# Optimization experiments

Hardware: AMD Instinct MI355X
Metric: run time of the kernel (lower is better)

## Reference

```python
"""One streaming inference step of a 2-layer YOCO-style hybrid encoder trunk.

Layer pattern (DEPTH layers): the first DEPTH//2 layers use an HGRN2 gated linear
recurrence (state expansion, output gate); the remaining layers use differential
attention (NoPE, block-causal chunk mask) that all read ONE shared K/V computed from
the residual stream after the last HGRN2 layer (including its MLP). Every layer has a
squared-ReLU MLP; every sub-layer uses sandwich RMSNorm (pre-norm on input, post-norm
on output, post-norm output added to the residual).

Inputs:
  x_prompt   (BATCH, SEQ, D_MODEL)          first SEQ frames of BATCH new streams
  x_sample   (DEC_BATCH, DEC_SEQ, D_MODEL)  next frames of DEC_BATCH running streams
  cache_k    (DEC_BATCH, PAST_LEN, DA_HEADS, 2, DA_HEAD_DIM)  shared diff-attn keys (k1,k2)
  cache_v    (DEC_BATCH, PAST_LEN, DA_HEADS, DA_V_DIM)        shared diff-attn values
  state_hgrn (N_A_LAYERS, DEC_BATCH, HG_HEADS, HG_K, HG_V)    HGRN2 recurrent states
  + weights (see setup_inputs)

Returns tuple:
  y_prompt          (BATCH, SEQ, D_MODEL)
  y_sample          (DEC_BATCH, DEC_SEQ, D_MODEL)
  k_prompt          (BATCH, SEQ, DA_HEADS, 2, DA_HEAD_DIM)       new K rows, prompt group
  v_prompt          (BATCH, SEQ, DA_HEADS, DA_V_DIM)             new V rows, prompt group
  state_hgrn_prompt (N_A_LAYERS, BATCH, HG_HEADS, HG_K, HG_V)    final HGRN2 states
  k_sample          (DEC_BATCH, DEC_SEQ, DA_HEADS, 2, DA_HEAD_DIM) new K rows, sample group
  v_sample          (DEC_BATCH, DEC_SEQ, DA_HEADS, DA_V_DIM)      new V rows, sample group
  state_hgrn_sample (N_A_LAYERS, DEC_BATCH, HG_HEADS, HG_K, HG_V) updated HGRN2 states
"""
import math
import jax, jax.numpy as jnp
from jax import lax

D_MODEL = 1024
BATCH = 8
SEQ = 8192
DEPTH = 2
DEC_BATCH = 16
DEC_SEQ = 16
PAST_LEN = 1024

CHUNK = 64
N_A_LAYERS = DEPTH // 2
N_B_LAYERS = DEPTH - N_A_LAYERS
HG_EXPAND = 128
HG_HEADS = D_MODEL // HG_EXPAND
HG_K = HG_EXPAND
HG_V = D_MODEL // HG_HEADS
DA_HEADS = 8
DA_HEAD_DIM = D_MODEL // (2 * DA_HEADS)
DA_V_DIM = 2 * DA_HEAD_DIM
D_FF = 4 * D_MODEL
Q_BLOCK = 128
NORM_EPS = 1e-6
LAMBDA_STD = 0.1


def _rmsnorm(x, g):
    x32 = x.astype(jnp.float32)
    y = x32 * lax.rsqrt(jnp.mean(jnp.square(x32), axis=-1, keepdims=True) + NORM_EPS)
    return (y * g.astype(jnp.float32)).astype(x.dtype)


def _sqrelu_mlp(x, w_up, w_down):
    return jnp.square(jax.nn.relu(x @ w_up)) @ w_down


def _gla_chunk_step(S, xs):
    q, k, v, g = xs
    C = q.shape[1]
    b = jnp.cumsum(g, axis=1)
    causal = jnp.tril(jnp.ones((C, C), dtype=bool))
    diff = b[:, :, None] - b[:, None, :]
    decay = jnp.exp(jnp.where(causal[None, :, :, None, None], diff, -jnp.inf))
    a = jnp.einsum('bthk,bshk,btshk->bhts', q, k, decay)
    o = jnp.einsum('bhts,bshv->bthv', a, v) + jnp.einsum('bthk,bhkv->bthv', q * jnp.exp(b), S)
    b_last = b[:, -1]
    S_new = jnp.exp(b_last)[..., None] * S + jnp.einsum(
        'bshk,bshv->bhkv', k * jnp.exp(b_last[:, None] - b), v)
    return S_new, o


def _hgrn2(a, s0, w_in, lb, onorm_g, w_o, is_prompt):
    B, T, _ = a.shape
    q, f, i, g = jnp.split(a @ w_in, 4, axis=-1)
    fg = lb + (1.0 - lb) * jax.nn.sigmoid(f.astype(jnp.float32))
    shp = (B, T, HG_HEADS, HG_K)
    qh = jax.nn.silu(q.astype(jnp.float32)).reshape(shp)
    kh = (1.0 - fg).reshape(shp)
    gh = jnp.log(fg).reshape(shp)
    vh = i.astype(jnp.float32).reshape(B, T, HG_HEADS, HG_V)
    S0 = s0.astype(jnp.float32)
    if is_prompt:
        nc = T // CHUNK
        def to_chunks(z):
            return z.reshape((B, nc, CHUNK) + z.shape[2:]).swapaxes(0, 1)
        S_new, o = lax.scan(_gla_chunk_step, S0, (to_chunks(qh), to_chunks(kh), to_chunks(vh), to_chunks(gh)))
        o = o.swapaxes(0, 1).reshape(B, T, HG_HEADS, HG_V)
    else:
        S_new, o = _gla_chunk_step(S0, (qh, kh, vh, gh))
    gate = jax.nn.silu(g.astype(jnp.float32)).reshape(B, T, HG_HEADS, HG_V)
    o = _rmsnorm(o, onorm_g.reshape(HG_HEADS, HG_V)) * gate
    return o.reshape(B, T, D_MODEL).astype(a.dtype) @ w_o, S_new


def _chunk_mask(qpos, kpos):
    return (kpos[None, :] // CHUNK) <= (qpos[:, None] // CHUNK)


def _diff_core(q, k, v, mask, lam):
    s = jnp.einsum('bqhcd,bkhcd->bhcqk', q, k).astype(jnp.float32) * (DA_HEAD_DIM ** -0.5)
    s = jnp.where(mask, s, -jnp.inf)
    p = jax.nn.softmax(s, axis=-1)
    w = p[:, :, 0] - lam * p[:, :, 1]
    return jnp.einsum('bhqk,bkhe->bqhe', w.astype(v.dtype), v)


def _diff_attn(a, k_new, v_new, past_k, past_v, w_q, lam_p, subln_g, w_o, layer_idx):
    B, T, _ = a.shape
    q = (a @ w_q).reshape(B, T, DA_HEADS, 2, DA_HEAD_DIM)
    lam_init = 0.8 - 0.6 * math.exp(-0.3 * layer_idx)
    lp = lam_p.astype(jnp.float32)
    lam = jnp.exp(jnp.sum(lp[0] * lp[1])) - jnp.exp(jnp.sum(lp[2] * lp[3])) + lam_init
    if past_k is None:
        nb = T // Q_BLOCK
        qb = q.reshape(B, nb, Q_BLOCK, DA_HEADS, 2, DA_HEAD_DIM).swapaxes(0, 1)
        kpos = jnp.arange(T)
        def blk(args):
            qi, start = args
            qpos = start + jnp.arange(Q_BLOCK)
            return _diff_core(qi, k_new, v_new, _chunk_mask(qpos, kpos), lam)
        o = lax.map(blk, (qb, jnp.arange(nb) * Q_BLOCK))
        o = o.swapaxes(0, 1).reshape(B, T, DA_HEADS, DA_V_DIM)
    else:
        P = past_k.shape[1]
        k = jnp.concatenate([past_k.astype(k_new.dtype), k_new], axis=1)
        v = jnp.concatenate([past_v.astype(v_new.dtype), v_new], axis=1)
        mask = _chunk_mask(P + jnp.arange(T), jnp.arange(P + T))
        o = _diff_core(q, k, v, mask, lam)
    o = _rmsnorm(o, subln_g) * (1.0 - lam_init)
    return o.reshape(B, T, D_MODEL) @ w_o


def _trunk(x, hg_state0, past_k, past_v, norm_g, w_hgrn_in, hgrn_lb_logits, hgrn_onorm_g,
           w_hgrn_out, kv_norm_g, w_kv, w_dq, diff_lambda, diff_subln_g, w_do, w_up, w_down):
    is_prompt = past_k is None
    B, T, _ = x.shape
    lb_all = jnp.cumsum(jax.nn.softmax(hgrn_lb_logits.astype(jnp.float32), axis=0), axis=0)
    h = x
    new_states = []
    k_new = None
    v_new = None
    for l in range(DEPTH):
        a = _rmsnorm(h, norm_g[l, 0])
        if l < N_A_LAYERS:
            m, s_new = _hgrn2(a, hg_state0[l], w_hgrn_in[l], lb_all[l], hgrn_onorm_g[l],
                              w_hgrn_out[l], is_prompt)
            new_states.append(s_new.astype(hg_state0.dtype))
        else:
            j = l - N_A_LAYERS
            if j == 0:
                kv = _rmsnorm(h, kv_norm_g) @ w_kv
                k_new = kv[..., :D_MODEL].reshape(B, T, DA_HEADS, 2, DA_HEAD_DIM)
                v_new = kv[..., D_MODEL:].reshape(B, T, DA_HEADS, DA_V_DIM)
            m = _diff_attn(a, k_new, v_new, past_k, past_v, w_dq[j], diff_lambda[j],
                           diff_subln_g[j], w_do[j], l)
        h = h + _rmsnorm(m, norm_g[l, 1])
        f = _sqrelu_mlp(_rmsnorm(h, norm_g[l, 2]), w_up[l], w_down[l])
        h = h + _rmsnorm(f, norm_g[l, 3])
    return h, k_new, v_new, jnp.stack(new_states)


def setup_inputs(seed: int = 0) -> dict:
    key = jax.random.key(seed)
    ks = jax.random.split(key, 20)
    f32 = jnp.float32
    def w(k, shape, fan_in):
        return jax.random.normal(k, shape, f32) * (fan_in ** -0.5)
    def gain(k, shape):
        return 1.0 + 0.01 * jax.random.normal(k, shape, f32)
    return {
        'x_prompt': jax.random.normal(ks[0], (BATCH, SEQ, D_MODEL), f32),
        'x_sample': jax.random.normal(ks[1], (DEC_BATCH, DEC_SEQ, D_MODEL), f32),
        'cache_k': jax.random.normal(ks[2], (DEC_BATCH, PAST_LEN, DA_HEADS, 2, DA_HEAD_DIM), f32),
        'cache_v': jax.random.normal(ks[3], (DEC_BATCH, PAST_LEN, DA_HEADS, DA_V_DIM), f32),
        'state_hgrn': 0.5 * jax.random.normal(ks[4], (N_A_LAYERS, DEC_BATCH, HG_HEADS, HG_K, HG_V), f32),
        'norm_g': gain(ks[5], (DEPTH, 4, D_MODEL)),
        'w_hgrn_in': w(ks[6], (N_A_LAYERS, D_MODEL, 4 * D_MODEL), D_MODEL),
        'hgrn_lb_logits': 0.1 * jax.random.normal(ks[7], (N_A_LAYERS + 1, D_MODEL), f32),
        'hgrn_onorm_g': gain(ks[8], (N_A_LAYERS, D_MODEL)),
        'w_hgrn_out': w(ks[9], (N_A_LAYERS, D_MODEL, D_MODEL), D_MODEL),
        'kv_norm_g': gain(ks[10], (D_MODEL,)),
        'w_kv': w(ks[11], (D_MODEL, 2 * D_MODEL), D_MODEL),
        'w_dq': w(ks[12], (N_B_LAYERS, D_MODEL, D_MODEL), D_MODEL),
        'diff_lambda': LAMBDA_STD * jax.random.normal(ks[13], (N_B_LAYERS, 4, DA_HEAD_DIM), f32),
        'diff_subln_g': gain(ks[14], (N_B_LAYERS, DA_V_DIM)),
        'w_do': w(ks[15], (N_B_LAYERS, D_MODEL, D_MODEL), D_MODEL),
        'w_up': w(ks[16], (DEPTH, D_MODEL, D_FF), D_MODEL),
        'w_down': w(ks[17], (DEPTH, D_FF, D_MODEL), D_FF),
    }


def reference(x_prompt, x_sample, cache_k, cache_v, state_hgrn, norm_g, w_hgrn_in, hgrn_lb_logits,
              hgrn_onorm_g, w_hgrn_out, kv_norm_g, w_kv, w_dq, diff_lambda, diff_subln_g, w_do,
              w_up, w_down):
    s0 = jnp.zeros((N_A_LAYERS, x_prompt.shape[0], HG_HEADS, HG_K, HG_V), x_prompt.dtype)
    y_prompt, k_prompt, v_prompt, st_prompt = _trunk(
        x_prompt, s0, None, None, norm_g, w_hgrn_in, hgrn_lb_logits, hgrn_onorm_g, w_hgrn_out,
        kv_norm_g, w_kv, w_dq, diff_lambda, diff_subln_g, w_do, w_up, w_down)
    y_sample, k_sample, v_sample, st_sample = _trunk(
        x_sample, state_hgrn, cache_k, cache_v, norm_g, w_hgrn_in, hgrn_lb_logits, hgrn_onorm_g,
        w_hgrn_out, kv_norm_g, w_kv, w_dq, diff_lambda, diff_subln_g, w_do, w_up, w_down)
    return (y_prompt, y_sample, k_prompt, v_prompt, st_prompt, k_sample, v_sample, st_sample)
```

## Files before the change

kernel.hip:

```cpp
#include <hip/hip_runtime.h>
#include <cstdio>
#include <cstdint>
namespace pg8 {
#define PG8_LAS __attribute__((address_space(3)))
typedef unsigned short bf16_t;
typedef short bf16x8 __attribute__((ext_vector_type(8)));
typedef float f32x4 __attribute__((ext_vector_type(4)));
typedef unsigned u32x4 __attribute__((ext_vector_type(4)));
constexpr int BM = 256, BK = 64, HALF = 128, HTB = HALF * BK * 2  , STAGE_BYTES = 8 * HTB, NXCD = 8, WGM = 8;

__host__ __device__ __forceinline__ int lds_byte(int r, int c) { const int st = (r >> 4) * 2 + (c >> 5), rr = r & 15, cc = c & 31, ob = rr * 64 + cc * 2; return st * 1024 + (ob ^ (((ob >> 9) & 1) << 5)); }
__host__ __device__ __forceinline__ void stage_rc(int b, int& R, int& C) { const int st = b / 1024, sb = b % 1024, swz = sb ^ (((sb >> 9) & 1) << 5); R = (st >> 1) * 16 + swz / 64; C = (st & 1) * 32 + (swz % 64) / 2; }
__host__ __device__ __forceinline__ int perm32(int rho) { const int n = rho >> 4, i = rho & 15; return 8 * (i >> 2) + 4 * n + (i & 3); }

struct Unit { int pm, pn; };
struct Gemm { const bf16_t* A; const bf16_t* Bt; int M, N, K; };

struct StaticOrder {
    int nM, nN, nwg, G, c, spl, nfull, ntk;
    __host__ __device__ __forceinline__ void init(int M, int N, int G_, int c_, int K = 0, int spl_ = 1) { nM = M / BM; nN = N / BM; G = G_; c = c_; spl = spl_; ntk = K / BK;
        if (spl > 1) { nM -= 1; nfull = nM * nN; nwg = nfull + nN * spl; } else { nfull = nwg = nM * nN; } }
    __host__ __device__ __forceinline__ bool next(int i, Unit& u) const {
        const long L = (long)i * G + c; if (L >= nwg) return false;
        if (L >= nfull) { const int j = (int)(L - nfull); u.pm = nM; u.pn = (j % nN) | ((j / nN + 1) << 8); return true; }
// ... 520 lines not shown
    o1.x = pk2(v[2].x * r, v[2].y * r); o1.y = pk2(v[2].z * r, v[2].w * r); o1.z = pk2(v[3].x * r, v[3].y * r); o1.w = pk2(v[3].z * r, v[3].w * r);
    *(v4u*)(orow + 8 * lane) = o0; *(v4u*)(orow + 512 + 8 * lane) = o1;
}

template <bool LAST>
__device__ __forceinline__ void norm_phase(const Frame& F, const bf16* MB, const float* pacc, const float* gpost, float* RS, float* out, bf16* XN) {
    const int gw = F.vcu * NWAVES + F.wave, NGW = F.G * NWAVES, lane = F.lane;
    f32x4 g[4]; { const f32x4* gp = (const f32x4*)gpost; g[0] = gp[2 * lane]; g[1] = gp[2 * lane + 1]; g[2] = gp[128 + 2 * lane]; g[3] = gp[128 + 2 * lane + 1]; }
    for (int row = gw; row < M; row += NGW) {
        const v4u m0 = *(const v4u*)(MB + (size_t)row * DM + 8 * lane), m1 = *(const v4u*)(MB + (size_t)row * DM + 512 + 8 * lane);
        const v4u x0 = *(const v4u*)(XN + (size_t)row * DM + 8 * lane), x1 = *(const v4u*)(XN + (size_t)row * DM + 512 + 8 * lane);
        const float hs = RS[row];
        f32x4 v[4], mm[4];
        v[0] = (f32x4){bflo(x0.x), bfhi(x0.x), bflo(x0.y), bfhi(x0.y)}; v[1] = (f32x4){bflo(x0.z), bfhi(x0.z), bflo(x0.w), bfhi(x0.w)};
        v[2] = (f32x4){bflo(x1.x), bfhi(x1.x), bflo(x1.y), bfhi(x1.y)}; v[3] = (f32x4){bflo(x1.z), bfhi(x1.z), bflo(x1.w), bfhi(x1.w)};
        mm[0] = (f32x4){bflo(m0.x), bfhi(m0.x), bflo(m0.y), bfhi(m0.y)}; mm[1] = (f32x4){bflo(m0.z), bfhi(m0.z), bflo(m0.w), bfhi(m0.w)};
        mm[2] = (f32x4){bflo(m1.x), bfhi(m1.x), bflo(m1.y), bfhi(m1.y)}; mm[3] = (f32x4){bflo(m1.z), bfhi(m1.z), bflo(m1.w), bfhi(m1.w)};
        if (row >= NP) {
            const f32x4* pp = (const f32x4*)(pacc + (size_t)(row - NP) * DM);
            mm[0] = pp[2 * lane]; mm[1] = pp[2 * lane + 1]; mm[2] = pp[128 + 2 * lane]; mm[3] = pp[128 + 2 * lane + 1];
#pragma unroll
            for (int p = 1; p < SPLK; ++p) { const f32x4* pq_ = pp + (size_t)p * (NS * DM / 4); mm[0] += pq_[2 * lane]; mm[1] += pq_[2 * lane + 1]; mm[2] += pq_[128 + 2 * lane]; mm[3] += pq_[128 + 2 * lane + 1]; }
        }
        float s = 0.f;
#pragma unroll
        for (int j = 0; j < 4; ++j) s += (mm[j].x * mm[j].x + mm[j].y * mm[j].y) + (mm[j].z * mm[j].z + mm[j].w * mm[j].w);
        const float r = rsqrtf(wave_sum(s) * (1.f / DM) + EPS);
        float s2 = 0.f;
#pragma unroll
        for (int j = 0; j < 4; ++j) { v[j] = v[j] * hs + mm[j] * r * g[j]; s2 += (v[j].x * v[j].x + v[j].y * v[j].y) + (v[j].z * v[j].z + v[j].w * v[j].w); }
        if (LAST) {
            f32x4* dr = (f32x4*)(out + (size_t)row * DM);
            dr[2 * lane] = v[0]; dr[2 * lane + 1] = v[1]; dr[128 + 2 * lane] = v[2]; dr[128 + 2 * lane + 1] = v[3];
        } else {
            const float ms = wave_sum(s2) * (1.f / DM) + EPS; const float r2 = rsqrtf(ms);
            if (lane == 0) RS[row] = sqrtf(ms);
            v4u o0, o1;
            o0.x = pk2(v[0].x * r2, v[0].y * r2); o0.y = pk2(v[0].z * r2, v[0].w * r2); o0.z = pk2(v[1].x * r2, v[1].y * r2); o0.w = pk2(v[1].z * r2, v[1].w * r2);
            o1.x = pk2(v[2].x * r2, v[2].y * r2); o1.y = pk2(v[2].z * r2, v[2].w * r2); o1.z = pk2(v[3].x * r2, v[3].y * r2); o1.w = pk2(v[3].z * r2, v[3].w * r2);
            *(v4u*)(XN + (size_t)row * DM + 8 * lane) = o0; *(v4u*)(XN + (size_t)row * DM + 512 + 8 * lane) = o1;
        }
    }
}

__device__ __forceinline__ float compute_lam(const float* lp, int lane) {
    const float a = wave_sum(lp[lane] * lp[64 + lane]), b = wave_sum(lp[128 + lane] * lp[192 + lane]);
    return __expf(a) - __expf(b) + LAM_INIT;
}

__device__ __forceinline__ void combine_phase(const Frame& F, const bf16* O1, const bf16* O2, const float* lp, const float* subg, bf16* OC) {
    const int gw = F.vcu * NWAVES + F.wave, NGW = F.G * NWAVES, lane = F.lane;
    const float lam = compute_lam(lp, lane);
    float sg[16];
#pragma unroll
    for (int e = 0; e < 16; ++e) sg[e] = subg[16 * (lane & 7) + e] * (1.0f - LAM_INIT);
    for (int row = gw; row < NP; row += NGW) {
        const size_t off = (size_t)row * DM + 16 * lane;
        const v4u a0 = *(const v4u*)(O1 + off), a1 = *(const v4u*)(O1 + off + 8), b0 = *(const v4u*)(O2 + off), b1 = *(const v4u*)(O2 + off + 8);
        float o[16];
        const unsigned aw[8] = {a0.x, a0.y, a0.z, a0.w, a1.x, a1.y, a1.z, a1.w}, bw[8] = {b0.x, b0.y, b0.z, b0.w, b1.x, b1.y, b1.z, b1.w};
        float s = 0.f;
#pragma unroll
        for (int e = 0; e < 8; ++e) { o[2 * e] = bflo(aw[e]) - lam * bflo(bw[e]); o[2 * e + 1] = bfhi(aw[e]) - lam * bfhi(bw[e]); s += o[2 * e] * o[2 * e] + o[2 * e + 1] * o[2 * e + 1]; }
        s += __shfl_xor(s, 1); s += __shfl_xor(s, 2); s += __shfl_xor(s, 4);
        const float r = rsqrtf(s * (1.f / 128.f) + EPS);
        v4u w0, w1;
        w0.x = pk2(o[0] * r * sg[0], o[1] * r * sg[1]); w0.y = pk2(o[2] * r * sg[2], o[3] * r * sg[3]); w0.z = pk2(o[4] * r * sg[4], o[5] * r * sg[5]); w0.w = pk2(o[6] * r * sg[6], o[7] * r * sg[7]);
        w1.x = pk2(o[8] * r * sg[8], o[9] * r * sg[9]); w1.y = pk2(o[10] * r * sg[10], o[11] * r * sg[11]); w1.z = pk2(o[12] * r * sg[12], o[13] * r * sg[13]); w1.w = pk2(o[14] * r * sg[14], o[15] * r * sg[15]);
        *(v4u*)(OC + off) = w0; *(v4u*)(OC + off + 8) = w1;
    }
}

namespace hg {
#define HGT 0
constexpr int QT_P = 136, KH_P = 72, ST_P = 136;
constexpr int L_QT = 0, L_KT = 17408, L_KHT = 34816, L_VT = 53248, L_AM = 71680, L_ST = 80896, L_BSUM = 115712, L_DL = 117760, L_SSQ = 118272, L_OST = 118784, OST_P = 72, L_RV = L_OST + 8 * 16 * OST_P * 2, L_END = L_RV + 64 * QT_P * 2;
static_assert(L_END <= LDS_BYTES, "hgrn LDS");
#define HG_MFMA(a, b, c) __builtin_amdgcn_mfma_f32_16x16x32_bf16((a), (b), (c), 0, 0, 0)
template <int ntok>
__device__ __forceinline__ void hgrn_item(LAS unsigned char* lds, const bf16* HG, bf16* OUT, const float* S0, float* Sout, long row0, int nchunk, int h, const float* onorm_g) {
    int tid_ = threadIdx.x; asm volatile("" : "+v"(tid_));
    const int tid = tid_, lane = tid & 63, wid = __builtin_amdgcn_readfirstlane(tid >> 6);
    const int kc = tid & 127, qt = wid >> 1, fr = lane & 15, fq = lane >> 4;
    LAS bf16* Qt = (LAS bf16*)(lds + L_QT); LAS bf16* Kt = (LAS bf16*)(lds + L_KT); LAS bf16* KhT = (LAS bf16*)(lds + L_KHT); LAS bf16* VT = (LAS bf16*)(lds + L_VT);
    LAS bf16* Am = (LAS bf16*)(lds + L_AM); LAS bf16* ST = (LAS bf16*)(lds + L_ST);
    LAS bf16* ost = (LAS bf16*)(lds + L_OST) + wid * (16 * OST_P);
    LAS float* bsum = (LAS float*)(lds + L_BSUM); LAS float* dlast = (LAS float*)(lds + L_DL); LAS float* ssq = (LAS float*)(lds + L_SSQ);
    const int ti = wid >> 1, vh = wid & 1;
    f32x4 sacc[8];
#pragma unroll
    for (int vt = 0; vt < 8; ++vt) {
#pragma unroll
        for (int i = 0; i < 4; ++i) sacc[vt][i] = S0 ? S0[(size_t)(16 * wid + 4 * fq + i) * 128 + 16 * vt + fr] : 0.f;
    }
    __syncthreads();
#pragma unroll
    for (int vt = 0; vt < 8; ++vt) { v2u w; w.x = pk2(sacc[vt][0], sacc[vt][1]); w.y = pk2(sacc[vt][2], sacc[vt][3]); *(LAS v2u*)(ST + (16 * vt + fr) * ST_P + 16 * wid + 4 * fq) = w; }
    float og[4];
#pragma unroll
    for (int j = 0; j < 4; ++j) og[j] = onorm_g[h * 128 + 16 * (4 * vh + j) + fr];
    LAS bf16* RV = (LAS bf16*)(lds + L_RV);
    v4u pq[2], pk[2], pv[2], pg[2];
#define HG_LOAD(c) do { _Pragma("unroll") for (int e = 0; e < 2; ++e) { const int id = tid + 512 * e, r_ = id >> 4, pc = id & 15; const int rc = (ntok >= 64 || r_ < ntok) ? r_ : ntok - 1; \
            const bf16* p = HG + (size_t)(row0 + (long)(c) * 64 + rc) * 4096 + h * 128 + pc * 8; pq[e] = *(const v4u*)p; pk[e] = *(const v4u*)(p + 1024); pv[e] = *(const v4u*)(p + 2048); } \
        _Pragma("unroll") for (int hh = 0; hh < 2; ++hh) { const int r_ = 16 * ti + (lane >> 2); const int rc = (ntok >= 64 || r_ < ntok) ? r_ : ntok - 1; \
            pg[hh] = *(const v4u*)(HG + (size_t)(row0 + (long)(c) * 64 + rc) * 4096 + 3072 + h * 128 + 64 * vh + 8 * ((lane & 3) + 4 * hh)); } } while (0)
    HG_LOAD(0);
    for (int c = 0; c < nchunk; ++c) {
        float q[16], k[16]; unsigned vpk[8]; v4u gcur[2];
#pragma unroll
        for (int e = 0; e < 2; ++e) { const int id = tid + 512 * e, r_ = id >> 4, pc = id & 15;
            *(LAS v4u*)(Qt + r_ * QT_P + pc * 8) = pq[e]; *(LAS v4u*)(Kt + r_ * QT_P + pc * 8) = pk[e]; *(LAS v4u*)(RV + r_ * QT_P + pc * 8) = pv[e]; }
        gcur[0] = pg[0]; gcur[1] = pg[1];
        if (c + 1 < nchunk) HG_LOAD(c + 1);
        __syncthreads();
        { unsigned short rv[16];
#pragma unroll
          for (int i = 0; i < 16; ++i) { const bool ok = (ntok >= 64) || (16 * qt + i) < ntok; const int o_ = (16 * qt + i) * QT_P + kc;
              const unsigned short tq_ = Qt[o_], tk_ = Kt[o_], tv_ = RV[o_]; q[i] = ok ? bf2f(tq_) : 0.f; k[i] = ok ? bf2f(tk_) : 0.f; rv[i] = ok ? tv_ : (unsigned short)0; }
#pragma unroll
          for (int i = 0; i < 8; ++i) vpk[i] = (unsigned)rv[2 * i] | ((unsigned)rv[2 * i + 1] << 16); }
        float g[16]; float run = 1.f;
#pragma unroll
        for (int i = 0; i < 16; ++i) { run *= (1.0f - k[i]); g[i] = run; }
        bsum[qt * 128 + kc] = run;
        __syncthreads();
        float off = 1.f, tot = 1.f;
#pragma unroll
        for (int j = 0; j < 4; ++j) { const float s_ = bsum[j * 128 + kc]; tot *= s_; off *= (j < qt) ? s_ : 1.f; }
        unsigned khp[8];
#pragma unroll
        for (int i = 0; i < 16; i += 2) {
            const float p0 = off * g[i], p1 = off * g[i + 1]; const float r0 = __builtin_amdgcn_rcpf(p0), r1 = __builtin_amdgcn_rcpf(p1);
            const unsigned qq = pk2(q[i] * p0, q[i + 1] * p1), kk = pk2(k[i] * r0, k[i + 1] * r1);
            Qt[(16 * qt + i) * QT_P + kc] = (bf16)(qq & 0xffffu); Qt[(16 * qt + i + 1) * QT_P + kc] = (bf16)(qq >> 16);
            Kt[(16 * qt + i) * QT_P + kc] = (bf16)(kk & 0xffffu); Kt[(16 * qt + i + 1) * QT_P + kc] = (bf16)(kk >> 16);
            khp[i >> 1] = pk2(k[i] * (tot * r0), k[i + 1] * (tot * r1));
        }
        *(LAS v4u*)(KhT + kc * KH_P + 16 * qt) = (v4u){khp[0], khp[1], khp[2], khp[3]}; *(LAS v4u*)(KhT + kc * KH_P + 16 * qt + 8) = (v4u){khp[4], khp[5], khp[6], khp[7]};
        *(LAS v4u*)(VT + kc * KH_P + 16 * qt) = (v4u){vpk[0], vpk[1], vpk[2], vpk[3]}; *(LAS v4u*)(VT + kc * KH_P + 16 * qt + 8) = (v4u){vpk[4], vpk[5], vpk[6], vpk[7]};
        if (qt == 0) dlast[kc] = tot;
        __syncthreads();
        { bf16x8 af[4];
#pragma unroll
          for (int kk = 0; kk < 4; ++kk) af[kk] = *(const LAS bf16x8*)(Qt + (16 * ti + fr) * QT_P + 32 * kk + 8 * fq);
#pragma unroll
          for (int jj = 0; jj < 2; ++jj) { const int sj = 2 * vh + jj;
            f32x4 a = (f32x4){0.f, 0.f, 0.f, 0.f};
            if (sj <= ti) { bf16x8 bfr[4];
#pragma unroll
                for (int kk = 0; kk < 4; ++kk) bfr[kk] = *(const LAS bf16x8*)(Kt + (16 * sj + fr) * QT_P + 32 * kk + 8 * fq);
                __builtin_amdgcn_sched_barrier(0);
#pragma unroll
                for (int kk = 0; kk < 4; ++kk) a = HG_MFMA(af[kk], bfr[kk], a);
            }
#pragma unroll
            for (int i = 0; i < 4; ++i) { const int t = 16 * ti + 4 * fq + i, s_ = 16 * sj + fr; const float val = (s_ <= t) ? a[i] : 0.f; Am[t * KH_P + s_] = (bf16)(pk2(val, 0.f) & 0xffffu); }
          } }
        __syncthreads();
        f32x4 oacc[4];
        { bf16x8 aA[2], aQ[4], bb[2][6];
#pragma unroll
          for (int kk = 0; kk < 2; ++kk) aA[kk] = *(const LAS bf16x8*)(Am + (16 * ti + fr) * KH_P + 32 * kk + 8 * fq);
#pragma unroll
          for (int kk = 0; kk < 4; ++kk) aQ[kk] = *(const LAS bf16x8*)(Qt + (16 * ti + fr) * QT_P + 32 * kk + 8 * fq);
#define HG_LDB(dst, vt_) do { _Pragma("unroll") for (int kk = 0; kk < 2; ++kk) dst[kk] = *(const LAS bf16x8*)(VT + (16 * (vt_) + fr) * KH_P + 32 * kk + 8 * fq); \
              _Pragma("unroll") for (int kk = 0; kk < 4; ++kk) dst[2 + kk] = *(const LAS bf16x8*)(ST + (16 * (vt_) + fr) * ST_P + 32 * kk + 8 * fq); } while (0)
          HG_LDB(bb[0], 4 * vh);
#pragma unroll
          for (int j = 0; j < 4; ++j) { f32x4 o = (f32x4){0.f, 0.f, 0.f, 0.f};
              if (j + 1 < 4) HG_LDB(bb[(j + 1) & 1], 4 * vh + j + 1);
              __builtin_amdgcn_sched_barrier(0);
#pragma unroll
              for (int kk = 0; kk < 2; ++kk) o = HG_MFMA(aA[kk], bb[j & 1][kk], o);
#pragma unroll
              for (int kk = 0; kk < 4; ++kk) o = HG_MFMA(aQ[kk], bb[j & 1][2 + kk], o);
              oacc[j] = o; }
#undef HG_LDB
        }
#pragma unroll
        for (int i = 0; i < 4; ++i) { float p = 0.f;
#pragma unroll
            for (int j = 0; j < 4; ++j) p += oacc[j][i] * oacc[j][i];
            p += dpp_f<0xB1>(p); p += dpp_f<0x4E>(p); p += dpp_f<0x124>(p); p += dpp_f<0x128>(p);
            if (fr == 0) ssq[vh * 64 + 16 * ti + 4 * fq + i] = p; }
        __syncthreads();
#pragma unroll
        for (int i = 0; i < 4; ++i) { const int t = 16 * ti + 4 * fq + i; const float r = rsqrtf((ssq[t] + ssq[64 + t]) * (1.f / 128.f) + EPS);
#pragma unroll
            for (int j = 0; j < 4; ++j) ost[(4 * fq + i) * OST_P + 16 * j + fr] = (bf16)(pk2(oacc[j][i] * r * og[j], 0.f) & 0xffffu); }
        asm volatile("s_waitcnt lgkmcnt(0)" ::: "memory");
#pragma unroll
        for (int hh = 0; hh < 2; ++hh) { const int orow = lane >> 2, och = (lane & 3) + 4 * hh; const v4u w = *(const LAS v4u*)(ost + orow * OST_P + 8 * och); const v4u gg = gcur[hh];
            v4u o4; o4.x = pk2(bflo(w.x) * bflo(gg.x), bfhi(w.x) * bfhi(gg.x)); o4.y = pk2(bflo(w.y) * bflo(gg.y), bfhi(w.y) * bfhi(gg.y));
            o4.z = pk2(bflo(w.z) * bflo(gg.z), bfhi(w.z) * bfhi(gg.z)); o4.w = pk2(bflo(w.w) * bflo(gg.w), bfhi(w.w) * bfhi(gg.w));
            if (ntok >= 64 || 16 * ti + orow < ntok) *(v4u*)(OUT + (size_t)(row0 + (long)c * 64 + 16 * ti + orow) * DM + h * 128 + 64 * vh + 8 * och) = o4; }
        asm volatile("s_waitcnt lgkmcnt(0)" ::: "memory");
        { float d[4];
#pragma unroll
          for (int i = 0; i < 4; ++i) d[i] = dlast[16 * wid + 4 * fq + i];
          bf16x8 aK[2];
#pragma unroll
          for (int kk = 0; kk < 2; ++kk) aK[kk] = *(const LAS bf16x8*)(KhT + (16 * wid + fr) * KH_P + 32 * kk + 8 * fq);
#pragma unroll
          for (int g4 = 0; g4 < 2; ++g4) { bf16x8 bv[4][2];
#pragma unroll
              for (int u = 0; u < 4; ++u)
#pragma unroll
                  for (int kk = 0; kk < 2; ++kk) bv[u][kk] = *(const LAS bf16x8*)(VT + (16 * (4 * g4 + u) + fr) * KH_P + 32 * kk + 8 * fq);
              __builtin_amdgcn_sched_barrier(0);
#pragma unroll
              for (int u = 0; u < 4; ++u) { const int vt = 4 * g4 + u; f32x4 a = sacc[vt];
#pragma unroll
                  for (int i = 0; i < 4; ++i) a[i] *= d[i];
#pragma unroll
                  for (int kk = 0; kk < 2; ++kk) a = HG_MFMA(aK[kk], bv[u][kk], a);
                  sacc[vt] = a;
                  v2u w; w.x = pk2(a[0], a[1]); w.y = pk2(a[2], a[3]); *(LAS v2u*)(ST + (16 * vt + fr) * ST_P + 16 * wid + 4 * fq) = w; } } }
    }
#undef HG_LOAD
#pragma unroll
    for (int vt = 0; vt < 8; ++vt) {
#pragma unroll
        for (int i = 0; i < 4; ++i) Sout[(size_t)(16 * wid + 4 * fq + i) * 128 + 16 * vt + fr] = sacc[vt][i];
    }
    __syncthreads();
}
}

namespace sa {
constexpr int SCP = 1044, NQ = 8;
constexpr int L_Q = 0, L_SC = 8192, L_OACC = L_SC + NQ * SCP * 4, L_O0 = L_OACC + 4 * NQ * 128 * 4, L_END = L_O0 + NQ * 128 * 4;
static_assert(L_END <= RING_BYTES, "sample attention LDS");
__device__ __forceinline__ void item(LAS unsigned char* lds, int it2, const bf16* Qb, const bf16* Kb, const bf16* Vb, const float* ck, const float* cv, bf16* OC, float lam, const float* subg) {
    int tid_ = threadIdx.x; asm volatile("" : "+v"(tid_));
    const int tid = tid_, lane = tid & 63, wid = __builtin_amdgcn_readfirstlane(tid >> 6);
    const int it = it2 >> 1, q0 = (it2 & 1) * NQ, b = it >> 3, h = it & 7;
    LAS float* Qs = (LAS float*)(lds + L_Q); LAS float* SC = (LAS float*)(lds + L_SC); LAS float* OA = (LAS float*)(lds + L_OACC); LAS float* O0 = (LAS float*)(lds + L_O0);
    const size_t srow = (size_t)NP + (size_t)b * 16;
    __syncthreads();
    if (tid < 256) { const int idx = tid * 4, c = idx >> 9, qq = (idx >> 6) & 7, d = idx & 63;
      const v2u w = *(const v2u*)(Qb + (srow + q0 + qq) * DM + h * 128 + c * 64 + d);
      Qs[idx] = bflo(w.x); Qs[idx + 1] = bfhi(w.x); Qs[idx + 2] = bflo(w.y); Qs[idx + 3] = bfhi(w.y); }
    __syncthreads();
    for (int c = 0; c < 2; ++c) {
        for (int key = tid; key < 1040; key += 512) {
            float s[NQ];
            float kd[64];
            if (key < 1024) { const f32x4* kp = (const f32x4*)(ck + (((size_t)b * 1024 + key) * 8 + h) * 128 + c * 64);
#pragma unroll
                for (int j = 0; j < 16; ++j) { const f32x4 t4 = kp[j]; kd[4 * j] = t4.x; kd[4 * j + 1] = t4.y; kd[4 * j + 2] = t4.z; kd[4 * j + 3] = t4.w; } }
            else { const v4u* kp = (const v4u*)(Kb + (srow + (key - 1024)) * DM + h * 128 + c * 64);
#pragma unroll
                for (int j = 0; j < 8; ++j) { const v4u t4 = kp[j]; kd[8 * j] = bflo(t4.x); kd[8 * j + 1] = bfhi(t4.x); kd[8 * j + 2] = bflo(t4.y); kd[8 * j + 3] = bfhi(t4.y);
                    kd[8 * j + 4] = bflo(t4.z); kd[8 * j + 5] = bfhi(t4.z); kd[8 * j + 6] = bflo(t4.w); kd[8 * j + 7] = bfhi(t4.w); } }
#pragma unroll
            for (int qq = 0; qq < NQ; ++qq) { const LAS f32x4* qp = (const LAS f32x4*)(Qs + c * (NQ * 64) + qq * 64); float a = 0.f;
#pragma unroll
                for (int j = 0; j < 16; ++j) { const f32x4 q4 = qp[j]; a += (kd[4 * j] * q4.x + kd[4 * j + 1] * q4.y) + (kd[4 * j + 2] * q4.z + kd[4 * j + 3] * q4.w); }
                s[qq] = a; }
#pragma unroll
            for (int qq = 0; qq < NQ; ++qq) SC[qq * SCP + key] = s[qq];
        }
        __syncthreads();
        { LAS float* row = SC + wid * SCP;
            float mx = -INFINITY; for (int key = lane; key < 1040; key += 64) mx = fmaxf(mx, row[key]);
            mx = wave_max(mx);
            float sm = 0.f; for (int key = lane; key < 1040; key += 64) { const float p = exp2f(row[key] - mx); row[key] = p; sm += p; }
            sm = wave_sum(sm); const float inv = 1.0f / sm;
            for (int key = lane; key < 1040; key += 64) row[key] *= inv; }
        __syncthreads();
        { const int e = tid & 127, kq = wid >> 1; float acc[NQ];
#pragma unroll
          for (int qq = 0; qq < NQ; ++qq) acc[qq] = 0.f;
          for (int key = kq * 256; key < kq * 256 + 256; key += 16) {
              float v[16];
#pragma unroll
              for (int u = 0; u < 16; ++u) v[u] = cv[(((size_t)b * 1024 + key + u) * 8 + h) * 128 + e];
#pragma unroll
              for (int qq = 0; qq < NQ; ++qq) {
#pragma unroll
                  for (int u4 = 0; u4 < 4; ++u4) { const f32x4 p4 = *(const LAS f32x4*)(SC + qq * SCP + key + 4 * u4); acc[qq] += (p4.x * v[4 * u4] + p4.y * v[4 * u4 + 1]) + (p4.z * v[4 * u4 + 2] + p4.w * v[4 * u4 + 3]); } } }
          { const int key = 1024 + 4 * kq; float v[4];
#pragma unroll
              for (int u = 0; u < 4; ++u) v[u] = bf2f(Vb[(srow + (key + u - 1024)) * DM + h * 128 + e]);
#pragma unroll
              for (int qq = 0; qq < NQ; ++qq) { const f32x4 p4 = *(const LAS f32x4*)(SC + qq * SCP + key); acc[qq] += (p4.x * v[0] + p4.y * v[1]) + (p4.z * v[2] + p4.w * v[3]); } }
#pragma unroll
          for (int qq = 0; qq < NQ; ++qq) OA[(kq * NQ + qq) * 128 + e] = acc[qq]; }
        __syncthreads();
        { const int qq = wid, e0 = lane * 2; float v[2];
#pragma unroll
          for (int j = 0; j < 2; ++j) v[j] = (OA[(0 * NQ + qq) * 128 + e0 + j] + OA[(1 * NQ + qq) * 128 + e0 + j]) + (OA[(2 * NQ + qq) * 128 + e0 + j] + OA[(3 * NQ + qq) * 128 + e0 + j]);
          if (c == 0) { O0[qq * 128 + e0] = v[0]; O0[qq * 128 + e0 + 1] = v[1]; }
          else { const float o0 = O0[qq * 128 + e0] - lam * v[0], o1 = O0[qq * 128 + e0 + 1] - lam * v[1];
              const float s = wave_sum(o0 * o0 + o1 * o1);
              const float r = rsqrtf(s * (1.f / 128.f) + EPS) * (1.0f - LAM_INIT);
              *(unsigned*)(OC + (srow + q0 + qq) * DM + h * 128 + e0) = pk2(o0 * r * subg[e0], o1 * r * subg[e0 + 1]); } }
        __syncthreads();
    }
}
}

__global__ void __launch_bounds__(NWAVES * 64, 2) yoco_fwd(Args args) {
    extern __shared__ __attribute__((aligned(16))) unsigned char lds[];
    cg::grid_group grid = cg::this_grid();
#define GRID_SYNC() do { asm volatile("s_waitcnt vmcnt(0) lgkmcnt(0)" ::: "memory"); __syncthreads(); \
        if (threadIdx.x == 0) { __builtin_amdgcn_fence(__ATOMIC_RELEASE, "agent"); asm volatile("s_waitcnt vmcnt(0)" ::: "memory"); \
            __hip_atomic_fetch_add(bar_ctr, 1u, __ATOMIC_RELAXED, __HIP_MEMORY_SCOPE_AGENT); bar_target += gridDim.x; \
            while (__hip_atomic_load(bar_ctr, __ATOMIC_RELAXED, __HIP_MEMORY_SCOPE_AGENT) < bar_target) __builtin_amdgcn_s_sleep(8); \
            __builtin_amdgcn_fence(__ATOMIC_ACQUIRE, "agent"); asm volatile("s_waitcnt vmcnt(0)" ::: "memory"); } \
        __syncthreads(); } while (0)
    unsigned* bar_ctr = (unsigned*)args.ws; unsigned bar_target = 0;
    grid.sync();
    Frame F;
    F.lds = (LAS unsigned char*)lds;
#define REFRESH() do { int t_ = threadIdx.x; asm volatile("" : "+v"(t_)); F.tid = t_; F.lane = t_ & 63; F.wave = __builtin_amdgcn_readfirstlane(t_ >> 6); } while (0)
    REFRESH();
    F.G = gridDim.x; { const int bx = blockIdx.x; F.vcu = (F.G % 8 == 0) ? (bx % 8) * (F.G / 8) + bx / 8 : bx; }
    unsigned char* ws = args.ws; float* out = args.out;
    const float* x_prompt = args.in[0]; const float* x_sample = args.in[1]; const float* cache_k = args.in[2]; const float* cache_v = args.in[3]; const float* state_hgrn = args.in[4];
    const float* norm_g = args.in[5]; const float* w_hgrn_in = args.in[6]; const float* lb_logits = args.in[7]; const float* onorm_g = args.in[8]; const float* w_hgrn_out = args.in[9];
    const float* kv_norm_g = args.in[10]; const float* w_kv = args.in[11]; const float* w_dq = args.in[12]; const float* diff_lambda = args.in[13]; const float* subln_g = args.in[14];
    const float* w_do = args.in[15]; const float* w_up = args.in[16]; const float* w_down = args.in[17];
    float* OML = (float*)(ws + WS_OML);
    bf16* Wt_in = (bf16*)(ws + WS_WIN); bf16* Wt_ho = (bf16*)(ws + WS_WHO); bf16* Wt_up0 = (bf16*)(ws + WS_WUP0); bf16* Wt_dn0 = (bf16*)(ws + WS_WDN0);
    bf16* Wt_qkv = (bf16*)(ws + WS_WQKV); bf16* Wt_do = (bf16*)(ws + WS_WDO); bf16* Wt_up1 = (bf16*)(ws + WS_WUP1); bf16* Wt_dn1 = (bf16*)(ws + WS_WDN1);
    bf16* XN = (bf16*)(ws + WS_XN); bf16* MB = (bf16*)(ws + WS_MB); bf16* R0 = (bf16*)(ws + WS_R0);
    bf16* QB = (bf16*)(ws + WS_Q); bf16* KB = (bf16*)(ws + WS_K); bf16* VB = (bf16*)(ws + WS_V); bf16* O1 = (bf16*)(ws + WS_O1); bf16* O2 = (bf16*)(ws + WS_O2); bf16* OC = QB; float* RS = (float*)(ws + WS_RS); float* PACC = (float*)(ws + WS_PACC);
    const int NGW = F.G * NWAVES;

    {
        const int gw = F.vcu * NWAVES + F.wave;
        LAS float* scr = (LAS float*)(F.lds + RING_OFF + F.wave * 16384);
        constexpr int I_SQ = (DM / 64) * (DM / 32), I_UP = (DM / 64) * (FF / 32), I_DN = (FF / 64) * (DM / 32), I_KV = (DM / 64) * (2 * DM / 32);
        constexpr int NITEMS = I_UP   + I_SQ   + 2 * I_UP + 2 * I_DN + I_SQ   + I_KV + I_SQ  ;
#define W_ITEM(it_) do { int r = (it_); \
            if (r < I_UP) { p0_transpose_item(w_hgrn_in, norm_g + 0 * DM, DM, FF, Wt_in, 0, scr, r, F.lane); break; } r -= I_UP; \
            if (r < I_SQ) { p0_transpose_item(w_hgrn_out, nullptr, DM, DM, Wt_ho, 0, scr, r, F.lane); break; } r -= I_SQ; \
            if (r < I_UP) { p0_transpose_item(w_up, norm_g + 2 * DM, DM, FF, Wt_up0, 0, scr, r, F.lane); break; } r -= I_UP; \
            if (r < I_UP) { p0_transpose_item(w_up + (size_t)DM * FF, norm_g + 6 * DM, DM, FF, Wt_up1, 0, scr, r, F.lane); break; } r -= I_UP; \
            if (r < I_DN) { p0_transpose_item(w_down, nullptr, FF, DM, Wt_dn0, 0, scr, r, F.lane); break; } r -= I_DN; \
            if (r < I_DN) { p0_transpose_item(w_down + (size_t)FF * DM, nullptr, FF, DM, Wt_dn1, 0, scr, r, F.lane); break; } r -= I_DN; \
            if (r < I_SQ) { p0_transpose_item(w_dq, norm_g + 4 * DM, DM, DM, Wt_qkv, 0, scr, r, F.lane); break; } r -= I_SQ; \
            if (r < I_KV) { p0_transpose_item(w_kv, kv_norm_g, DM, 2 * DM, Wt_qkv, DM, scr, r, F.lane); break; } r -= I_KV; \
            p0_transpose_item(w_do, nullptr, DM, DM, Wt_do, 0, scr, r, F.lane); } while (0)
        for (int it = gw; it < ((F.G > 192) ? I_UP : NITEMS); it += NGW) W_ITEM(it);
        if (blockIdx.x == 0) { for (int c = F.tid; c < DM; c += NWAVES * 64) { const float l0 = lb_logits[c], l1 = lb_logits[DM + c]; OML[c] = 1.0f / (1.0f + __expf(l0 - l1)); } }
        for (int m = gw; m < M; m += NGW) rms_row_to_bf16(m < NP ? x_prompt + (size_t)m * DM : x_sample + (size_t)(m - NP) * DM, XN + (size_t)m * DM, RS + m, F.lane);
    }
    GRID_SYNC(); if (STOP_AFTER == 0) return;

    {
        pg8::Gemm g{XN, Wt_in, M, FF, DM}; pg8::StaticOrder S; S.init(M, FF, F.G, (int)blockIdx.x);
        pg8::EpiAct<2> E{R0, FF, OML, nullptr, nullptr, 0, 1.f};
        pg8::gemm_phase<pg8::EpiAct<2>, pg8::StaticOrder, PG8_ALIGN, PG8_SP2>(F.lds + RING_OFF, g, S, E);
    }
    GRID_SYNC(); if (STOP_AFTER == 1) { REFRESH(); for (int row = F.vcu * NWAVES + F.wave; row < NP; row += NGW) for (int c = F.lane; c < DM; c += 64) { out[(size_t)row * DM + c] = bf2f(R0[(size_t)row * FF + c]); out[O_KP + (size_t)row * DM + c] = bf2f(R0[(size_t)row * FF + 3072 + c]); } return; }

    if ((int)blockIdx.x >= 192) {
        REFRESH();
        LAS float* scr = (LAS float*)(F.lds + RING_OFF + F.wave * 16384);
        constexpr int I_SQ = (DM / 64) * (DM / 32), I_UP = (DM / 64) * (FF / 32), I_DN = (FF / 64) * (DM / 32), I_KV = (DM / 64) * (2 * DM / 32);
        constexpr int NITEMS = I_UP + I_SQ + 2 * I_UP + 2 * I_DN + I_SQ + I_KV + I_SQ;
        const int nidle = ((int)F.G - 192) * NWAVES;
        for (int it = I_UP + ((int)blockIdx.x - 192) * NWAVES + F.wave; it < NITEMS; it += nidle) W_ITEM(it);
    }
    for (int it = blockIdx.x; it < 64 + 128; it += F.G) {
        if (it < 64) { const int b = it >> 3, h = it & 7;
            hg::hgrn_item<64>(F.lds + RING_OFF, R0, O2, nullptr, out + O_STP + (size_t)it * 16384, (long)b * 8192, 128, h, onorm_g); }
        else { const int is = it - 64, b = is >> 3, h = is & 7;
            hg::hgrn_item<16>(F.lds + RING_OFF, R0, O2, state_hgrn + (size_t)is * 16384, out + O_STS + (size_t)is * 16384, (long)NP + b * 16, 1, h, onorm_g); }
    }
    GRID_SYNC(); if (STOP_AFTER == 2) { REFRESH(); for (int row = F.vcu * NWAVES + F.wave; row < M; row += NGW) for (int c = F.lane; c < DM; c += 64) out[(size_t)row * DM + c] = bf2f(XN[(size_t)row * DM + c]) - bf2f(MB[(size_t)row * DM + c]);
        for (size_t i = (size_t)blockIdx.x * 512 + F.tid; i < (size_t)192 * 16384; i += (size_t)F.G * 512) { const float a = (i < (size_t)64 * 16384) ? out[O_STP + i] : out[O_STS + i - (size_t)64 * 16384]; out[(size_t)1024 * DM + i] = a - ((const float*)(ws + 900 * MiB))[i]; }
        return; }

    {
        pg8::Gemm g{O2, Wt_ho, M, DM, DM}; pg8::StaticOrder S; S.init(M, DM, F.G, (int)blockIdx.x, DM, SPLK);
        pg8::EpiAct<0> E{MB, DM, nullptr, nullptr, nullptr, 0, 1.f, PACC};
        pg8::gemm_phase<pg8::EpiAct<0>, pg8::StaticOrder, PG8_ALIGN, PG8_SP2>(F.lds + RING_OFF, g, S, E);
    }
    GRID_SYNC(); if (STOP_AFTER == 3) { REFRESH(); for (int row = F.vcu * NWAVES + F.wave; row < M; row += NGW) for (int c = F.lane; c < DM; c += 64) out[(size_t)row * DM + c] = bf2f(MB[(size_t)row * DM + c]); return; }
    REFRESH(); norm_phase<false>(F, MB, PACC, norm_g + 1 * DM, RS, out, XN);
    GRID_SYNC(); if (STOP_AFTER == 4) return;
    {
        pg8::Gemm g{XN, Wt_up0, M, FF, DM}; pg8::StaticOrder S; S.init(M, FF, F.G, (int)blockIdx.x);
        pg8::EpiAct<1> E{R0, FF, nullptr, nullptr, nullptr, 0, 1.f};
        pg8::gemm_phase<pg8::EpiAct<1>, pg8::StaticOrder, PG8_ALIGN, PG8_SP2>(F.lds + RING_OFF, g, S, E);
    }
    GRID_SYNC(); if (STOP_AFTER == 5) return;
    {
        pg8::Gemm g{R0, Wt_dn0, M, DM, FF}; pg8::StaticOrder S; S.init(M, DM, F.G, (int)blockIdx.x, FF, SPLK);
        pg8::EpiAct<0> E{MB, DM, nullptr, nullptr, nullptr, 0, 1.f, PACC};
        pg8::gemm_phase<pg8::EpiAct<0>, pg8::StaticOrder, PG8_ALIGN, PG8_SP2>(F.lds + RING_OFF, g, S, E);
    }
    GRID_SYNC(); if (STOP_AFTER == 6) return;
    REFRESH(); norm_phase<false>(F, MB, PACC, norm_g + 3 * DM, RS, out, XN);
    GRID_SYNC(); if (STOP_AFTER == 7) return;
    {
        pg8::Gemm g{XN, Wt_qkv, M, 3 * DM, DM}; pg8::StaticOrder S; S.init(M, 3 * DM, F.G, (int)blockIdx.x);
        pg8::EpiAct<3> E{QB, DM, nullptr, out + O_KP, out + O_KS, (size_t)(WS_K - WS_Q) / 2, attn_body::C2};
        pg8::gemm_phase<pg8::EpiAct<3>, pg8::StaticOrder, PG8_ALIGN, PG8_SP2>(F.lds + RING_OFF, g, S, E);
    }
    GRID_SYNC(); if (STOP_AFTER == 8) return;
    {
        const attn_body::AttnTensors AT{(const attn_body::bf16*)QB, (const attn_body::bf16*)KB, (const attn_body::bf16*)VB, (attn_body::bf16*)O1, (attn_body::bf16*)O2};
        const attn_body::StaticOrder S((int)F.G, (int)blockIdx.x);
        attn_body::attn_phase<attn_body::StaticOrder>((char*)lds + RING_OFF, AT, S);
        asm volatile("s_waitcnt vmcnt(0) lgkmcnt(0)" ::: "memory"); __syncthreads();
        REFRESH(); const float lam = compute_lam(diff_lambda, F.lane);
        for (int it = F.vcu; it < 256; it += F.G) sa::item(F.lds + RING_OFF, it, QB, KB, VB, cache_k, cache_v, OC, lam, subln_g);
    }
    GRID_SYNC(); if (STOP_AFTER == 9) return;
    REFRESH(); combine_phase(F, O1, O2, diff_lambda, subln_g, OC);
    GRID_SYNC(); if (STOP_AFTER == 10) return;
    {
        pg8::Gemm g{OC, Wt_do, M, DM, DM}; pg8::StaticOrder S; S.init(M, DM, F.G, (int)blockIdx.x, DM, SPLK);
        pg8::EpiAct<0> E{MB, DM, nullptr, nullptr, nullptr, 0, 1.f, PACC};
        pg8::gemm_phase<pg8::EpiAct<0>, pg8::StaticOrder, PG8_ALIGN, PG8_SP2>(F.lds + RING_OFF, g, S, E);
    }
    GRID_SYNC(); if (STOP_AFTER == 11) return;
    REFRESH(); norm_phase<false>(F, MB, PACC, norm_g + 5 * DM, RS, out, XN);
    GRID_SYNC(); if (STOP_AFTER == 12) return;
    {
        pg8::Gemm g{XN, Wt_up1, M, FF, DM}; pg8::StaticOrder S; S.init(M, FF, F.G, (int)blockIdx.x);
        pg8::EpiAct<1> E{R0, FF, nullptr, nullptr, nullptr, 0, 1.f};
        pg8::gemm_phase<pg8::EpiAct<1>, pg8::StaticOrder, PG8_ALIGN, PG8_SP2>(F.lds + RING_OFF, g, S, E);
    }
    GRID_SYNC(); if (STOP_AFTER == 13) return;
    {
        pg8::Gemm g{R0, Wt_dn1, M, DM, FF}; pg8::StaticOrder S; S.init(M, DM, F.G, (int)blockIdx.x, FF, SPLK);
        pg8::EpiAct<0> E{MB, DM, nullptr, nullptr, nullptr, 0, 1.f, PACC};
        pg8::gemm_phase<pg8::EpiAct<0>, pg8::StaticOrder, PG8_ALIGN, PG8_SP2>(F.lds + RING_OFF, g, S, E);
    }
    GRID_SYNC(); if (STOP_AFTER == 14) return;
    REFRESH(); norm_phase<true>(F, MB, PACC, norm_g + 7 * DM, RS, out, XN);
}

extern "C" void kernel_launch(void* const* d_in, const int* in_sizes, int n_in, void* d_out, int out_size, void* d_ws, size_t ws_size, hipStream_t stream) {
    static int grid = 0;
    if (grid == 0) {
        if (n_in != 18 || in_sizes[0] != NP * DM || (size_t)out_size != O_END || ws_size < WS_END) {
            fprintf(stderr, "kernel_launch: shape mismatch: n_in %d in0 %d out %d ws %zu (need out %zu ws %zu); nothing launched\n", n_in, n_in > 0 ? in_sizes[0] : -1, out_size, ws_size, (size_t)O_END, (size_t)WS_END); grid = -1; return; }
        int dev = 0, cus = 0, per_cu = 0;
        if (hipGetDevice(&dev) != hipSuccess || hipDeviceGetAttribute(&cus, hipDeviceAttributeMultiprocessorCount, dev) != hipSuccess) { fprintf(stderr, "kernel_launch: device query failed\n"); grid = -1; return; }
        if (hipFuncSetAttribute((const void*)yoco_fwd, hipFuncAttributeMaxDynamicSharedMemorySize, LDS_BYTES) != hipSuccess) { fprintf(stderr, "kernel_launch: hipFuncSetAttribute failed\n"); grid = -1; return; }
        if (hipOccupancyMaxActiveBlocksPerMultiprocessor(&per_cu, (const void*)yoco_fwd, NWAVES * 64, LDS_BYTES) != hipSuccess || per_cu < 1) { fprintf(stderr, "kernel_launch: occupancy query says %d\n", per_cu); per_cu = 1; }
        (void)hipGetLastError();
        grid = cus;
    }
    if (grid < 0) return;
    if (hipMemsetAsync(d_ws, 0, 256, stream) != hipSuccess) { fprintf(stderr, "kernel_launch: memset failed\n"); return; }
    Args a{};
    for (int i = 0; i < 18; ++i) a.in[i] = (const float*)d_in[i];
    a.out = (float*)d_out; a.ws = (unsigned char*)d_ws;
    void* kargs[] = {&a};
    hipError_t e = hipLaunchCooperativeKernel((const void*)yoco_fwd, dim3(grid), dim3(NWAVES * 64), kargs, LDS_BYTES, stream);
    if (e != hipSuccess) fprintf(stderr, "kernel_launch: cooperative launch failed: %s (grid %d)\n", hipGetErrorString(e), grid);
}
```

Before: 7.227 ms.

## Replace flat grid barrier with hierarchical per-XCD two-level barrier

Swaps the single global atomic counter used for grid-wide syncs for a two-level barrier. Blocks first arrive on a per-XCD counter and generation word; only the last arriver on each XCD touches a shared top-level counter. Per-XCD population is discovered once at startup and cached in LDS, and spin loops carry a timeout escape. This aims to cut atomic contention and cross-die traffic at each phase boundary, at the cost of a larger zeroed control region, extra LDS words, and more complex barrier logic.

After: 7.149 ms. About the same (-1.1%).

```diff
diff --git a/kernel.hip b/kernel.hip
--- a/kernel.hip
+++ b/kernel.hip
@@ -846,16 +846,82 @@
 }
 }
 
+#define XB_TMO      128
+#define XB_XCNT(j)  (256  + 64 * (j))
+#define XB_XSUB(j)  (1280 + 64 * (j))
+#define XB_XGEN(j)  (2304 + 64 * (j))
+#define XB_TOP      3328
+#define XB_TOPGEN   3392
+#define XCD_BAR_WORDS 3456
+#define XB_SPIN_CAP (1u << 18)
+
+__device__ __forceinline__ unsigned xb_ld(unsigned* p)              { return __hip_atomic_load(p, __ATOMIC_RELAXED, __HIP_MEMORY_SCOPE_AGENT); }
+__device__ __forceinline__ unsigned xb_add(unsigned* p, unsigned v) { return __hip_atomic_fetch_add(p, v, __ATOMIC_RELAXED, __HIP_MEMORY_SCOPE_AGENT); }
+__device__ __forceinline__ unsigned xb_xcc_id() { return (unsigned)__builtin_amdgcn_s_getreg((3 << 11) | 20) & 0xFu; }
+#define XB_SPIN(cond, bar) do { unsigned _sp = 0; while (cond) { __builtin_amdgcn_s_sleep(1); \
+    if ((++_sp & 255u) == 0u) { if (xb_ld(&(bar)[XB_TMO])) break; if (_sp > XB_SPIN_CAP) { atomicAdd(&(bar)[XB_TMO], 1u); break; } } } } while (0)
+
+struct XcdBarrier {
+    unsigned* bar; unsigned x;
+    volatile LAS unsigned* st;
+};
+
+__device__ __forceinline__ XcdBarrier xcd_barrier_post(unsigned* bar, volatile LAS unsigned* st) {
+    XcdBarrier b; b.bar = bar; b.x = xb_xcc_id(); b.st = st;
+    if (threadIdx.x == 0) (void)xb_add(&bar[XB_XCNT(b.x)], 1u);
+    return b;
+}
+__device__ __forceinline__ void xcd_barrier_complete(unsigned* bar, unsigned x, unsigned& nloc, unsigned& nx) {
+    const unsigned G = gridDim.x * gridDim.y * gridDim.z;
+    unsigned sum, cnt, mine, sp = 0u;
+    for (;;) {
+        sum = 0u; cnt = 0u; mine = 0u;
+#pragma unroll
+        for (unsigned j = 0; j < 16; ++j) { const unsigned c = xb_ld(&bar[XB_XCNT(j)]); sum += c; cnt += (c > 0u) ? 1u : 0u; mine = (j == x) ? c : mine; }
+        if (sum == G) break;
+        __builtin_amdgcn_s_sleep(1);
+        if ((++sp & 255u) == 0u) { if (xb_ld(&bar[XB_TMO])) break; if (sp > XB_SPIN_CAP) { atomicAdd(&bar[XB_TMO], 1u); break; } }
+    }
+    nloc = mine > 0u ? mine : 1u; nx = cnt > 0u ? cnt : 1u;
+}
+
+__device__ __forceinline__ void xcd_barrier(const XcdBarrier& b) {
+    asm volatile("s_waitcnt vmcnt(0)" ::: "memory");
+    __syncthreads();
+    if (threadIdx.x == 0) {
+        unsigned* bar = b.bar;
+        __builtin_amdgcn_s_waitcnt(0);
+        unsigned nloc = b.st[0], nx = b.st[1];
+        if (nloc == 0u) { xcd_barrier_complete(bar, b.x, nloc, nx); b.st[0] = nloc; b.st[1] = nx; }
+        const unsigned old = xb_add(&bar[XB_XSUB(b.x)], 1u);
+        const unsigned gen = old / nloc;
+        if (old + 1u == (gen + 1u) * nloc) {
+            __builtin_amdgcn_fence(__ATOMIC_RELEASE, "agent");
+            asm volatile("s_waitcnt vmcnt(0)" ::: "memory");
+            const unsigned og = xb_add(&bar[XB_TOP], 1u);
+            const unsigned tg = og / nx;
+            if (og + 1u == (tg + 1u) * nx) xb_add(&bar[XB_TOPGEN], 1u);
+            else XB_SPIN(xb_ld(&bar[XB_TOPGEN]) == tg, bar);
+            __builtin_amdgcn_fence(__ATOMIC_ACQUIRE, "agent");
+            xb_add(&bar[XB_XGEN(b.x)], 1u);
+            asm volatile("s_waitcnt vmcnt(0)" ::: "memory");
+        } else {
+            XB_SPIN(xb_ld(&bar[XB_XGEN(b.x)]) == gen, bar);
+            __builtin_amdgcn_fence(__ATOMIC_ACQUIRE, "agent");
+            asm volatile("s_waitcnt vmcnt(0)" ::: "memory");
+        }
+    }
+    __syncthreads();
+}
+
 __global__ void __launch_bounds__(NWAVES * 64, 2) yoco_fwd(Args args) {
     extern __shared__ __attribute__((aligned(16))) unsigned char lds[];
     cg::grid_group grid = cg::this_grid();
-#define GRID_SYNC() do { asm volatile("s_waitcnt vmcnt(0) lgkmcnt(0)" ::: "memory"); __syncthreads(); \
-        if (threadIdx.x == 0) { __builtin_amdgcn_fence(__ATOMIC_RELEASE, "agent"); asm volatile("s_waitcnt vmcnt(0)" ::: "memory"); \
-            __hip_atomic_fetch_add(bar_ctr, 1u, __ATOMIC_RELAXED, __HIP_MEMORY_SCOPE_AGENT); bar_target += gridDim.x; \
-            while (__hip_atomic_load(bar_ctr, __ATOMIC_RELAXED, __HIP_MEMORY_SCOPE_AGENT) < bar_target) __builtin_amdgcn_s_sleep(8); \
-            __builtin_amdgcn_fence(__ATOMIC_ACQUIRE, "agent"); asm volatile("s_waitcnt vmcnt(0)" ::: "memory"); } \
-        __syncthreads(); } while (0)
-    unsigned* bar_ctr = (unsigned*)args.ws; unsigned bar_target = 0;
+#define GRID_SYNC() xcd_barrier(xbar)
+    volatile LAS unsigned* xb_st = (volatile LAS unsigned*)((LAS unsigned char*)lds + 155136);
+    if (threadIdx.x < 2) xb_st[threadIdx.x] = 0u;
+    __syncthreads();
+    XcdBarrier xbar = xcd_barrier_post((unsigned*)args.ws, xb_st);
     grid.sync();
     Frame F;
     F.lds = (LAS unsigned char*)lds;
@@ -995,7 +1061,7 @@
         grid = cus;
     }
     if (grid < 0) return;
-    if (hipMemsetAsync(d_ws, 0, 256, stream) != hipSuccess) { fprintf(stderr, "kernel_launch: memset failed\n"); return; }
+    if (hipMemsetAsync(d_ws, 0, 16384, stream) != hipSuccess) { fprintf(stderr, "kernel_launch: memset failed\n"); return; }
     Args a{};
     for (int i = 0; i < 18; ++i) a.in[i] = (const float*)d_in[i];
     a.out = (float*)d_out; a.ws = (unsigned char*)d_ws;
```
